# Kernel tuning notes

Hardware: AMD Instinct MI355X
Metric: run time of the kernel (lower is better)

The kernel has to match this reference:

```python
"""Hybrid YOCO-style decoder trunk: short gated convolution layers followed by
forgetting-attention (FoX) layers that all read ONE shared K/V + forget-gate
cache computed from the residual stream after the last short-conv layer.
Every sub-layer is pre-RMSNorm and adaLN-modulated (shift, scale, gate) by a
per-sequence conditioning vector c. Channel mixer: dense squared-ReLU MLP.

Inputs:  x (BATCH, SEQ, D_MODEL) float32, c (BATCH, D_MODEL) float32, weights.
Output:  (BATCH, SEQ, D_MODEL) residual stream after DEPTH layers.
"""
import math
import jax, jax.numpy as jnp
from jax import lax

D_MODEL = 1024
BATCH = 2
SEQ = 8192
DEPTH = 4

N_A = DEPTH // 2
N_B = DEPTH - N_A
N_HEADS = 16
HEAD_DIM = D_MODEL // N_HEADS
D_FF = 4 * D_MODEL
CONV_W = 3
Q_BLOCK = 128
N_MOD = 6
EPS = 1e-6


def rms_norm(x, g):
    xf = x.astype(jnp.float32)
    y = xf * lax.rsqrt(jnp.mean(xf * xf, axis=-1, keepdims=True) + EPS)
    return y.astype(x.dtype) * g


def modulate(h, shift, scale):
    return h * (1 + scale[:, None, :]) + shift[:, None, :]


def short_conv_mixer(h, w_in, conv_w, w_out):
    """y = W_out( Bg * conv3( Cg * xv ) ), [Bg, Cg, xv] = h @ W_in; causal depthwise conv."""
    d = h.shape[-1]
    u = h @ w_in
    b_g, c_g, xv = jnp.split(u, 3, axis=-1)
    z = c_g * xv
    zc = lax.conv_general_dilated(
        z, conv_w[:, None, :],
        window_strides=(1,), padding=[(CONV_W - 1, 0)],
        dimension_numbers=("NWC", "WIO", "NWC"),
        feature_group_count=d)
    return (b_g * zc) @ w_out


def squared_relu_mlp(h, w1, w2):
    a = jax.nn.relu(h @ w1)
    return (a * a) @ w2


def shared_kv(x, kv_norm_g, w_kv, k_norm_g, w_f, b_f):
    """Key/value side of every FoX layer, computed once from the stream.
    Returns k, v (B, S, H, hd) and cumulative log forget F (B, H, S) float32."""
    b, s, d = x.shape
    h = rms_norm(x, kv_norm_g)
    k, v = jnp.split(h @ w_kv, 2, axis=-1)
    k = rms_norm(k.reshape(b, s, N_HEADS, HEAD_DIM), k_norm_g)
    v = v.reshape(b, s, N_HEADS, HEAD_DIM)
    log_f = jax.nn.log_sigmoid((h @ w_f + b_f).astype(jnp.float32))
    F = jnp.cumsum(log_f, axis=1)
    return k, v, jnp.transpose(F, (0, 2, 1))


def fox_mixer(h, q_w, q_norm_g, o_w, k, v, F):
    """Causal softmax attention with logit[t,s] += F[t] - F[s], swept in query blocks."""
    b, s, d = h.shape
    nblk = s // Q_BLOCK
    q = rms_norm((h @ q_w).reshape(b, s, N_HEADS, HEAD_DIM), q_norm_g)
    q_blocks = q.reshape(b, nblk, Q_BLOCK, N_HEADS, HEAD_DIM).transpose(1, 0, 2, 3, 4)
    F_blocks = F.reshape(b, N_HEADS, nblk, Q_BLOCK).transpose(2, 0, 1, 3)
    offsets = jnp.arange(nblk, dtype=jnp.int32) * Q_BLOCK
    key_pos = jnp.arange(s, dtype=jnp.int32)
    scale = 1.0 / math.sqrt(HEAD_DIM)

    def one_block(args):
        qb, Fq, off = args
        logits = jnp.einsum("bqhd,bkhd->bhqk", qb, k).astype(jnp.float32) * scale
        logits = logits + (Fq[..., :, None] - F[..., None, :])
        q_pos = off + jnp.arange(Q_BLOCK, dtype=jnp.int32)
        causal = key_pos[None, :] <= q_pos[:, None]
        logits = jnp.where(causal[None, None], logits, -1e30)
        p = jax.nn.softmax(logits, axis=-1)
        return jnp.einsum("bhqk,bkhd->bqhd", p.astype(v.dtype), v)

    out = lax.map(one_block, (q_blocks, F_blocks, offsets))
    out = out.transpose(1, 0, 2, 3, 4).reshape(b, s, d)
    return out @ o_w


def setup_inputs(seed: int = 0) -> dict:
    key = jax.random.key(seed)
    ks = jax.random.split(key, 24)
    D, H, hd, FF = D_MODEL, N_HEADS, HEAD_DIM, D_FF
    nrm = lambda k, shape, s: jax.random.normal(k, shape, jnp.float32) * s
    gain = lambda k, shape: 1.0 + 0.05 * jax.random.normal(k, shape, jnp.float32)
    return {
        "x": nrm(ks[0], (BATCH, SEQ, D), 1.0),
        "c": nrm(ks[1], (BATCH, D), 1.0),
        "ada_w": nrm(ks[2], (DEPTH, D, N_MOD * D), 0.5 * D ** -0.5),
        "ada_b": nrm(ks[3], (DEPTH, N_MOD * D), 0.1),
        "norm_mix_g": gain(ks[4], (DEPTH, D)),
        "norm_mlp_g": gain(ks[5], (DEPTH, D)),
        "sc_w_in": nrm(ks[6], (N_A, D, 3 * D), D ** -0.5),
        "sc_conv": nrm(ks[7], (N_A, CONV_W, D), CONV_W ** -0.5),
        "sc_w_out": nrm(ks[8], (N_A, D, D), D ** -0.5),
        "kv_norm_g": gain(ks[9], (D,)),
        "w_kv": nrm(ks[10], (D, 2 * D), D ** -0.5),
        "k_norm_g": gain(ks[11], (hd,)),
        "w_f": nrm(ks[12], (D, H), 0.5 * D ** -0.5),
        "b_f": jax.random.uniform(ks[13], (H,), jnp.float32, 1.0, 6.0),
        "q_w": nrm(ks[14], (N_B, D, D), D ** -0.5),
        "q_norm_g": gain(ks[15], (N_B, hd)),
        "o_w": nrm(ks[16], (N_B, D, D), D ** -0.5),
        "mlp_w1": nrm(ks[17], (DEPTH, D, FF), D ** -0.5),
        "mlp_w2": nrm(ks[18], (DEPTH, FF, D), FF ** -0.5),
    }


def reference(x, c, ada_w, ada_b, norm_mix_g, norm_mlp_g, sc_w_in, sc_conv, sc_w_out,
              kv_norm_g, w_kv, k_norm_g, w_f, b_f, q_w, q_norm_g, o_w, mlp_w1, mlp_w2):
    c_act = jax.nn.silu(c)
    k = v = F = None
    for l in range(DEPTH):
        mod = c_act @ ada_w[l] + ada_b[l]
        sh_m, sc_m, g_m, sh_f, sc_f, g_f = jnp.split(mod, N_MOD, axis=-1)
        h = modulate(rms_norm(x, norm_mix_g[l]), sh_m, sc_m)
        if l < N_A:
            y = short_conv_mixer(h, sc_w_in[l], sc_conv[l], sc_w_out[l])
        else:
            i = l - N_A
            y = fox_mixer(h, q_w[i], q_norm_g[i], o_w[i], k, v, F)
        x = x + g_m[:, None, :] * y
        h = modulate(rms_norm(x, norm_mlp_g[l]), sh_f, sc_f)
        x = x + g_f[:, None, :] * squared_relu_mlp(h, mlp_w1[l], mlp_w2[l])
        if l == N_A - 1:
            k, v, F = shared_kv(x, kv_norm_g, w_kv, k_norm_g, w_f, b_f)
    return x
```

## Files before the change

kernel.hip:

```cpp
#include <hip/hip_runtime.h>
#include <cstdio>
#include <cstdint>
namespace pg8 {
#define PG8_LAS __attribute__((address_space(3)))
typedef unsigned short bf16_t;
typedef short bf16x8 __attribute__((ext_vector_type(8)));
typedef float f32x4 __attribute__((ext_vector_type(4)));
typedef unsigned u32x4 __attribute__((ext_vector_type(4)));
constexpr int BM = 256, BK = 64, HALF = 128, HTB = HALF * BK * 2  , STAGE_BYTES = 8 * HTB, NXCD = 8, WGM = 8;

__host__ __device__ __forceinline__ int lds_byte(int r, int c) { const int st = (r >> 4) * 2 + (c >> 5), rr = r & 15, cc = c & 31, ob = rr * 64 + cc * 2; return st * 1024 + (ob ^ (((ob >> 9) & 1) << 5)); }
__host__ __device__ __forceinline__ void stage_rc(int b, int& R, int& C) { const int st = b / 1024, sb = b % 1024, swz = sb ^ (((sb >> 9) & 1) << 5); R = (st >> 1) * 16 + swz / 64; C = (st & 1) * 32 + (swz % 64) / 2; }
__host__ __device__ __forceinline__ int perm32(int rho) { const int n = rho >> 4, i = rho & 15; return 8 * (i >> 2) + 4 * n + (i & 3); }

struct Unit { int pm, pn; };
struct Gemm { const bf16_t* A; const bf16_t* Bt; int M, N, K; };

struct StaticOrder {
    int nM, nN, nwg, G, c;
    __host__ __device__ void init(int M, int N, int G_, int c_) { nM = M / BM; nN = N / BM; nwg = nM * nN; G = G_; c = c_; }
    __host__ __device__ bool next(int i, Unit& u) const {
        const long L = (long)i * G + c; if (L >= nwg) return false;
        int wgid = (int)L; { const int q = nwg / NXCD, r = nwg % NXCD, xcd = wgid % NXCD, off = wgid / NXCD; wgid = (xcd < r ? xcd * (q + 1) : r * (q + 1) + (xcd - r) * q) + off; }
        const int nig = WGM * nN, gid = wgid / nig, fm = gid * WGM, gsz = (nM - fm) < WGM ? (nM - fm) : WGM;
// ... 209 lines not shown
using f32x16=__attribute__((ext_vector_type(16)))float;
using u32x4=__attribute__((ext_vector_type(4)))unsigned;
constexpr int BATCH=2,NHEAD=16,SEQ=8192,D=64,DM=NHEAD*D;
constexpr int NW=8,QBLK=32,QB=QBLK*NW,KVBLK=64,NQB=SEQ/QB;
constexpr int ATTN_PITCH=DM, ATTN_UNIT_ROWS=QB;
__device__ __forceinline__ int crow(int r,int hi){return (r&3)+8*(r>>2)+4*hi;}
#define SBAR() __builtin_amdgcn_sched_barrier(0)
__device__ __forceinline__ void cmask(f32x16&p0,f32x16&p1,int jb,int qrel,int hi){
  const float NEG=-INFINITY; int kb=64*jb+4*hi;
  #pragma unroll
  for(int r=0;r<16;++r){int kv=kb+(r&3)+8*(r>>2); if(kv>qrel)p0[r]=NEG; if(kv+32>qrel)p1[r]=NEG;}
}

constexpr int NSLOT=3, SLOTB=8192;
constexpr int LDS_K=0, LDS_V=NSLOT*SLOTB, LDS_WS=2*NSLOT*SLOTB, LDS_OST=LDS_WS+NW*64*4, LDS_BIAS=LDS_OST+NW*4096, LDS_BYTES=LDS_BIAS+SEQ*4;
constexpr float C2=0.125f*1.4426950408889634f;
__device__ __forceinline__ void glds16(const void*gsrc,unsigned lds_dst){unsigned keep;
  asm volatile("s_mov_b32 %0, m0\n\ts_mov_b32 m0, %2\n\ts_nop 0\n\tglobal_load_lds_dwordx4 %1, off\n\ts_mov_b32 m0, %0":"=&s"(keep):"v"(gsrc),"s"(lds_dst):"memory");}
__device__ __forceinline__ float max3f(float a,float b,float c){float r;asm("v_max3_f32 %0, %1, %2, %3":"=v"(r):"v"(a),"v"(b),"v"(c));return r;}
__device__ __forceinline__ float max2f(float a,float b){float r;asm("v_max_f32_e32 %0, %1, %2":"=v"(r):"v"(a),"v"(b));return r;}
__device__ __forceinline__ float fadd_s(float a,float b){float r;asm("v_add_f32_e32 %0, %1, %2":"=v"(r):"v"(a),"v"(b));return r;}
__device__ __forceinline__ float fsub_s(float a,float b){float r;asm("v_sub_f32_e32 %0, %1, %2":"=v"(r):"v"(a),"v"(b));return r;}
typedef float f32x2_t __attribute__((ext_vector_type(2))); typedef __bf16 bf16x2_t __attribute__((ext_vector_type(2)));
__device__ __forceinline__ unsigned cvtpk_s(float lo,float hi){f32x2_t v={lo,hi};bf16x2_t b=__builtin_convertvector(v,bf16x2_t);return __builtin_bit_cast(unsigned,b);}
#define WAIT_BAR(N) asm volatile("s_waitcnt vmcnt(" #N ") lgkmcnt(0)\n\ts_barrier":::"memory")

__device__ __forceinline__ void qkt(f32x16&p0,f32x16&p1,const char*Kslot,const bf16x8*qr,const f32x16&negm,int r32,int hi){
  const char*kb=Kslot+hi*1024+r32*16;
  #pragma unroll
  for(int d0=0;d0<4;++d0){
    const bf16x8 b0=*reinterpret_cast<const bf16x8*>(kb+d0*2048);
    const bf16x8 b1=*reinterpret_cast<const bf16x8*>(kb+d0*2048+512);
    if(d0==0){p0=__builtin_amdgcn_mfma_f32_32x32x16_bf16(b0,qr[0],negm,0,0,0);p1=__builtin_amdgcn_mfma_f32_32x32x16_bf16(b1,qr[0],negm,0,0,0);}
    else{p0=__builtin_amdgcn_mfma_f32_32x32x16_bf16(b0,qr[d0],p0,0,0,0);p1=__builtin_amdgcn_mfma_f32_32x32x16_bf16(b1,qr[d0],p1,0,0,0);}}
}
typedef __attribute__((address_space(3))) const char* lds_cptr;
typedef short v4i16_t __attribute__((ext_vector_type(4)));
__device__ __forceinline__ void kload8(bf16x8*kf,lds_cptr kp){
  kf[0]=*(const __attribute__((address_space(3))) bf16x8*)(kp);      kf[1]=*(const __attribute__((address_space(3))) bf16x8*)(kp+512);
  kf[2]=*(const __attribute__((address_space(3))) bf16x8*)(kp+2048); kf[3]=*(const __attribute__((address_space(3))) bf16x8*)(kp+2560);
  kf[4]=*(const __attribute__((address_space(3))) bf16x8*)(kp+4096); kf[5]=*(const __attribute__((address_space(3))) bf16x8*)(kp+4608);
  kf[6]=*(const __attribute__((address_space(3))) bf16x8*)(kp+6144); kf[7]=*(const __attribute__((address_space(3))) bf16x8*)(kp+6656);
}
__device__ __forceinline__ void kload2(bf16x8*kf,lds_cptr kp,int j){ kf[2*j]=*(const __attribute__((address_space(3))) bf16x8*)(kp+j*2048); kf[2*j+1]=*(const __attribute__((address_space(3))) bf16x8*)(kp+j*2048+512); }
__device__ __forceinline__ s16x4 vtr(lds_cptr p){ return __builtin_bit_cast(s16x4,__builtin_amdgcn_ds_read_tr16_b64_v4i16((__attribute__((address_space(3))) v4i16_t*)p)); }
__device__ __forceinline__ float rowmax(const f32x16&p0,const f32x16&p1){
  float a=max3f(p0[0],p0[1],p1[0]),b=max3f(p0[2],p0[3],p1[1]);a=max3f(a,p1[2],p1[3]);
  #pragma unroll
  for(int r=4;r<16;r+=4){a=max3f(a,p0[r],p0[r+1]);b=max3f(b,p0[r+2],p0[r+3]);a=max3f(a,p1[r],p1[r+1]);b=max3f(b,p1[r+2],p1[r+3]);}
  const float m=max2f(a,b);
  auto rr=__builtin_amdgcn_permlane32_swap(__float_as_uint(m),__float_as_uint(m),false,false);
  return max2f(__uint_as_float(rr[0]),__uint_as_float(rr[1]));
}
__device__ __forceinline__ void pv(f32x16*o,int vb,bf16x8 pa0,bf16x8 pa1,bf16x8 pa2,bf16x8 pa3){
  #pragma unroll
  for(int d0=0;d0<2;++d0){s16x4 lo[4],hi[4];
    #pragma unroll
    for(int ks=0;ks<4;++ks){
      asm volatile("ds_read_b64_tr_b16 %0,%1 offset:%c2":"=&v"(lo[ks]):"v"(vb),"i"(d0*4096+ks*1024):"memory");
      asm volatile("ds_read_b64_tr_b16 %0,%1 offset:%c2":"=&v"(hi[ks]):"v"(vb),"i"(d0*4096+ks*1024+512):"memory");}
    asm volatile("s_waitcnt lgkmcnt(0)":::"memory");SBAR();
    #define PK(k) (bf16x8){lo[k][0],lo[k][1],lo[k][2],lo[k][3],hi[k][0],hi[k][1],hi[k][2],hi[k][3]}
    o[d0]=__builtin_amdgcn_mfma_f32_32x32x16_bf16(pa0,PK(0),o[d0],0,0,0);
    o[d0]=__builtin_amdgcn_mfma_f32_32x32x16_bf16(pa1,PK(1),o[d0],0,0,0);
    o[d0]=__builtin_amdgcn_mfma_f32_32x32x16_bf16(pa2,PK(2),o[d0],0,0,0);
    o[d0]=__builtin_amdgcn_mfma_f32_32x32x16_bf16(pa3,PK(3),o[d0],0,0,0);
    #undef PK
  }
}

#ifndef ATTN_STORE16
#define ATTN_STORE16(p,v) (*(u32x4*)(p)=(v))
#endif
template<int THRL> __device__ __forceinline__ void attn_unit(int b,int h,int qb,const bf16*Q,const bf16*__restrict__ K,const bf16*__restrict__ V,bf16*O,const float*__restrict__ Fh,char*shm){
  int tid_=threadIdx.x; asm volatile("":"+v"(tid_)); const int tid=tid_,lane=tid&63,r32=lane&31,hi=lane>>5; const int wid=__builtin_amdgcn_readfirstlane(tid>>6);
  const long rowbase=(long)b*SEQ; const int q0=qb*QB;
  const bf16*Qw=Q+(rowbase+q0+wid*QBLK)*DM+h*D;
  const bf16*Kh=K+rowbase*DM+h*D,*Vh=V+rowbase*DM+h*D;
  const unsigned lds0=(unsigned)(uintptr_t)shm;
  float*wsf=(float*)(shm+LDS_WS)+wid*64;
  const bf16*ksrc=Kh+(long)lane*DM+wid*8;
  const bf16*vsrc=Vh+(long)(16*(wid&3)+(lane>>2))*DM+(wid>>2)*32+(lane&3)*8;
  const unsigned kdst=lds0+LDS_K+wid*1024, vdst=lds0+LDS_V+wid*1024;
  #define DMA_K(t,slot) glds16(ksrc+(long)(t)*KVBLK*DM,(unsigned)__builtin_amdgcn_readfirstlane(kdst+(slot)))
  #define DMA_V(t,slot) glds16(vsrc+(long)(t)*KVBLK*DM,(unsigned)__builtin_amdgcn_readfirstlane(vdst+(slot)))
  const int vb0=(int)(lds0+LDS_V)+((lane>>4)&1)*32+(lane&3)*8+(4*hi+((lane&15)>>2))*64;
  const char*Kbase=shm+LDS_K; bf16x8 kf[8];
  const lds_cptr shm3=(lds_cptr)shm; const lds_cptr kp0=shm3+LDS_K+hi*1024+r32*16; const lds_cptr vp0=shm3+LDS_V+((lane>>4)&1)*32+(lane&3)*8+(4*hi+((lane&15)>>2))*64;
  const int NT=(q0+QB)/KVBLK;
  typedef float f32x4b __attribute__((ext_vector_type(4)));
  __attribute__((address_space(3))) float* biasL=(__attribute__((address_space(3))) float*)((__attribute__((address_space(3))) char*)shm+LDS_BIAS);
  const float fref=Fh[q0]; f32x4b bvv[4];
  int tid_o=tid; asm volatile("":"+v"(tid_o));
  #pragma unroll
  for(int k=0;k<4;++k){const int idx=(k*512+tid_o)*4; bvv[k]=(f32x4b){0.f,0.f,0.f,0.f}; if(idx<NT*KVBLK)bvv[k]=*reinterpret_cast<const f32x4b*>(Fh+idx);}
  DMA_K(0,0);DMA_V(0,0);DMA_K(1,SLOTB);
  bf16x8 qr[4];
  #pragma unroll
  for(int d0=0;d0<4;++d0)qr[d0]=*reinterpret_cast<const bf16x8*>(&Qw[(long)r32*DM+d0*16+hi*8]);
  float mhat=0.f,l_reg=0.f;f32x16 o[2];o[0]=f32x16{};o[1]=f32x16{};const f32x16 zero16=f32x16{};
  const int qrel=wid*QBLK+r32;
  #define CMASK(P0,P1,t) do{int jb_=(t)-(NT-4); if(jb_>=0)cmask(P0,P1,jb_,qrel,hi);}while(0)
  bool resc=false;
  #define START(P0,P1) do{ const float rm=rowmax(P0,P1); resc=false; \
    { const float dl=rm; mhat=fadd_s(mhat,dl); \
      _Pragma("unroll") for(int r=0;r<16;++r){P0[r]=fsub_s(P0[r],dl);P1[r]=fsub_s(P1[r],dl);} \
      } \
    _Pragma("unroll") for(int r=0;r<16;++r)P0[r]=__builtin_amdgcn_exp2f(P0[r]); }while(0)
  #define RESC() do{ if(resc){ asm volatile("s_waitcnt lgkmcnt(0)":::"memory"); \
      _Pragma("unroll") for(int d_=0;d_<2;++d_) _Pragma("unroll") for(int r=0;r<16;++r)o[d_][r]*=wsf[crow(r,hi)]; } }while(0)
  f32x16 pA0,pA1,pB0,pB1;
  int sl_prev=0,sl_cur=0,sl_next=SLOTB;
  #define ROT() do{sl_prev=sl_cur;sl_cur=sl_next;sl_next=(sl_next==(NSLOT-1)*SLOTB)?0:sl_next+SLOTB;}while(0)
  DMA_K(2,2*SLOTB);
  #pragma unroll
  for(int k=0;k<4;++k){const int idx=(k*512+tid_o)*4; if(idx<NT*KVBLK)*reinterpret_cast<__attribute__((address_space(3))) f32x4b*>(biasL+idx)=(fref-bvv[k])*1.4426950408889634f;}
  #define BIAS(P0,P1,t) do{ const __attribute__((address_space(3))) f32x4b* bp_=reinterpret_cast<const __attribute__((address_space(3))) f32x4b*>(biasL+(t)*KVBLK+4*hi); \
    _Pragma("unroll") for(int g_=0;g_<4;++g_){ const f32x4b b0_=bp_[2*g_], b1_=bp_[2*g_+8]; \
      _Pragma("unroll") for(int i_=0;i_<4;++i_){ P0[4*g_+i_]+=b0_[i_]; P1[4*g_+i_]+=b1_[i_]; } } }while(0)
  #define BIASM(P0,P1,t) do{ const __attribute__((address_space(3))) f32x4b* bp_=reinterpret_cast<const __attribute__((address_space(3))) f32x4b*>(biasL+(t)*KVBLK+4*hi); \
    _Pragma("unroll") for(int g_=0;g_<4;++g_){ const f32x4b b0_=bp_[2*g_], b1_=bp_[2*g_+8]; \
      _Pragma("unroll") for(int i_=0;i_<4;++i_){ P0[4*g_+i_]=b0_[i_]-mhat; P1[4*g_+i_]=b1_[i_]-mhat; } } }while(0)
  WAIT_BAR(3);
  qkt(pA0,pA1,Kbase,qr,zero16,r32,hi);asm volatile("s_nop 15\n\ts_nop 7":"+v"(pA0),"+v"(pA1));BIAS(pA0,pA1,0);CMASK(pA0,pA1,0);
  START(pA0,pA1);
  _Pragma("unroll") for(int r=0;r<16;++r)pA1[r]=__builtin_amdgcn_exp2f(pA1[r]);
  WAIT_BAR(0);
  DMA_K(3,0);DMA_V(1,SLOTB);
  ROT();
  kload8(kf,kp0+sl_cur);
  WAIT_BAR(2);
  s16x4 vlo[8],vhi[8]; u32x4 pw0,pw1,pw2,pw3;
  #define PKW(P,B) cvtpk_s(P[B],P[B+1])
  #define PAF(k) __builtin_bit_cast(bf16x8,pw##k)
  #define VFR(i) (bf16x8){vlo[i][0],vlo[i][1],vlo[i][2],vlo[i][3],vhi[i][0],vhi[i][1],vhi[i][2],vhi[i][3]}
  #define PIN(x) asm volatile("":"+v"(x))
  #define MX3(a,b,c) __builtin_fmaxf(__builtin_fmaxf((a),(b)),(c))
  #define GAPA(MF,A0,A1,A2,A3,W0,W1,PW) do{ MF; sacc+=A0; sacc+=A1; sacc+=A2; sacc+=A3; PIN(sacc); W0; W1; PIN(PW); SBAR(); }while(0)
  #define EX(v) __builtin_amdgcn_exp2f(v)
  #define GAPB(MF,X,B) do{ MF; X[B]=EX(X[B]); X[B+1]=EX(X[B+1]); X[B+2]=EX(X[B+2]); X[B+3]=EX(X[B+3]); PIN(X); SBAR(); }while(0)
  #define VRD(i) do{ vlo[i]=vtr(vp_+(((i)>>2)*4096+((i)&3)*1024)); vhi[i]=vtr(vp_+(((i)>>2)*4096+((i)&3)*1024+512)); }while(0)
  #define KRD(G,j) do{ if(G){ kload2(kf,kp0+sl_next,j); SBAR(); } }while(0)
  #define STEP(C0,C1,P0,P1,t,GK,GV,GL) do{ BIASM(C0,C1,t); SBAR(); \
    const lds_cptr vp_=vp0+sl_prev; \
    VRD(0); SBAR(); float sacc=(P0[0]+P0[1]); \
    GAPA(C0=__builtin_amdgcn_mfma_f32_32x32x16_bf16(kf[0],qr[0],C0,0,0,0), P0[2],P0[3],P0[4],P0[5],     pw0[0]=PKW(P0,0), pw0[1]=PKW(P0,2), pw0); \
    VRD(4); SBAR(); GAPA(C1=__builtin_amdgcn_mfma_f32_32x32x16_bf16(kf[1],qr[0],C1,0,0,0), P0[6],P0[7],P0[8],P0[9],     pw0[2]=PKW(P0,4), pw0[3]=PKW(P0,6), pw0); \
    VRD(1); SBAR(); GAPA(C0=__builtin_amdgcn_mfma_f32_32x32x16_bf16(kf[2],qr[1],C0,0,0,0),   P0[10],P0[11],P0[12],P0[13], pw1[0]=PKW(P0,8), pw1[1]=PKW(P0,10), pw1); \
    VRD(5); SBAR(); GAPA(C1=__builtin_amdgcn_mfma_f32_32x32x16_bf16(kf[3],qr[1],C1,0,0,0),   P0[14],P0[15],P1[0],P1[1],   pw1[2]=PKW(P0,12),pw1[3]=PKW(P0,14), pw1); \
    VRD(2); SBAR(); GAPA(C0=__builtin_amdgcn_mfma_f32_32x32x16_bf16(kf[4],qr[2],C0,0,0,0),   P1[2],P1[3],P1[4],P1[5],     pw2[0]=PKW(P1,0), pw2[1]=PKW(P1,2), pw2); \
    VRD(6); SBAR(); GAPA(C1=__builtin_amdgcn_mfma_f32_32x32x16_bf16(kf[5],qr[2],C1,0,0,0),   P1[6],P1[7],P1[8],P1[9],     pw2[2]=PKW(P1,4), pw2[3]=PKW(P1,6), pw2); \
    VRD(3); SBAR(); GAPA(C0=__builtin_amdgcn_mfma_f32_32x32x16_bf16(kf[6],qr[3],C0,0,0,0),   P1[10],P1[11],P1[12],P1[13], pw3[0]=PKW(P1,8), pw3[1]=PKW(P1,10), pw3); \
    VRD(7); SBAR(); GAPA(C1=__builtin_amdgcn_mfma_f32_32x32x16_bf16(kf[7],qr[3],C1,0,0,0),   P1[14],P1[15],0.f,0.f,       pw3[2]=PKW(P1,12),pw3[3]=PKW(P1,14), pw3); \
    l_reg+=sacc; \
    if(GK){DMA_K((t)+3,sl_cur);} if(GV){DMA_V((t)+1,sl_next);} \
    CMASK(C0,C1,t); \
    { float a=MX3(C0[0],C0[1],C1[0]),b=MX3(C0[2],C0[3],C1[1]); a=MX3(a,C1[2],C1[3]); \
      _Pragma("unroll") for(int r=4;r<16;r+=4){a=MX3(a,C0[r],C0[r+1]);b=MX3(b,C0[r+2],C0[r+3]);a=MX3(a,C1[r],C1[r+1]);b=MX3(b,C1[r+2],C1[r+3]);} \
      float rm=__builtin_fmaxf(a,b); { auto rr=__builtin_amdgcn_permlane32_swap(__float_as_uint(rm),__float_as_uint(rm),false,false); rm=__builtin_fmaxf(__uint_as_float(rr[0]),__uint_as_float(rr[1])); } \
      resc=false; \
      if(__builtin_expect(__any(rm>(float)THRL),0)){ const float dl=__builtin_fmaxf(rm,0.f); mhat+=dl; \
        _Pragma("unroll") for(int r=0;r<16;++r){C0[r]-=dl;C1[r]-=dl;} \
        const float f=__builtin_amdgcn_exp2f(-dl); l_reg*=f; if(hi==0)wsf[r32]=f; resc=true; } } \
    SBAR(); \
    GAPB(o[0]=__builtin_amdgcn_mfma_f32_32x32x16_bf16(PAF(0),VFR(0),o[0],0,0,0), C0,0); \
    GAPB(o[1]=__builtin_amdgcn_mfma_f32_32x32x16_bf16(PAF(0),VFR(4),o[1],0,0,0), C0,4); \
    KRD(GL,0); GAPB(o[0]=__builtin_amdgcn_mfma_f32_32x32x16_bf16(PAF(1),VFR(1),o[0],0,0,0), C0,8); \
    KRD(GL,1); GAPB(o[1]=__builtin_amdgcn_mfma_f32_32x32x16_bf16(PAF(1),VFR(5),o[1],0,0,0), C0,12); \
    KRD(GL,2); GAPB(o[0]=__builtin_amdgcn_mfma_f32_32x32x16_bf16(PAF(2),VFR(2),o[0],0,0,0), C1,0); \
    KRD(GL,3); GAPB(o[1]=__builtin_amdgcn_mfma_f32_32x32x16_bf16(PAF(2),VFR(6),o[1],0,0,0), C1,4); \
    GAPB(o[0]=__builtin_amdgcn_mfma_f32_32x32x16_bf16(PAF(3),VFR(3),o[0],0,0,0), C1,8); \
    GAPB(o[1]=__builtin_amdgcn_mfma_f32_32x32x16_bf16(PAF(3),VFR(7),o[1],0,0,0), C1,12); \
    }while(0)
  int t=1;
  #undef CMASK
  #define CMASK(P0,P1,t) do{}while(0)
  for(;t+5<NT;t+=2){
    STEP(pB0,pB1,pA0,pA1,t,true,true,true);     WAIT_BAR(2); RESC(); ROT();
    STEP(pA0,pA1,pB0,pB1,t+1,true,true,true);   WAIT_BAR(2); RESC(); ROT();
  }
  #undef CMASK
  #define CMASK(P0,P1,t) do{int jb_=(t)-(NT-4); if(jb_>=0)cmask(P0,P1,jb_,qrel,hi);}while(0)
  #define ENDW(tt) do{ if((tt)+3<NT){WAIT_BAR(2);} else if((tt)+2<NT){WAIT_BAR(1);} else {WAIT_BAR(0);} }while(0)
  for(;t+1<NT;t+=2){
    STEP(pB0,pB1,pA0,pA1,t,(t+3<NT),(t+1<NT),(t+1<NT));       ENDW(t);   RESC(); ROT();
    STEP(pA0,pA1,pB0,pB1,t+1,(t+4<NT),(t+2<NT),(t+2<NT));     ENDW(t+1); RESC(); ROT();
  }
  STEP(pB0,pB1,pA0,pA1,NT-1,false,false,false); RESC();
  { float sacc=pB0[0]+pB0[1]; _Pragma("unroll") for(int r=2;r<16;++r)sacc+=pB0[r]; _Pragma("unroll") for(int r=0;r<16;++r)sacc+=pB1[r]; l_reg+=sacc;
    pw0=(u32x4){PKW(pB0,0),PKW(pB0,2),PKW(pB0,4),PKW(pB0,6)};pw1=(u32x4){PKW(pB0,8),PKW(pB0,10),PKW(pB0,12),PKW(pB0,14)};pw2=(u32x4){PKW(pB1,0),PKW(pB1,2),PKW(pB1,4),PKW(pB1,6)};pw3=(u32x4){PKW(pB1,8),PKW(pB1,10),PKW(pB1,12),PKW(pB1,14)};
    SBAR(); pv(o,vb0+sl_cur,PAF(0),PAF(1),PAF(2),PAF(3)); }
  #undef PKW
  #undef PAF
  #undef VFR
  #undef PIN
  #undef MX3
  #undef GAPA
  #undef GAPB
  #undef EX
  #undef VRD
  #undef KRD
  #undef STEP
  #undef ENDW
  {auto rr=__builtin_amdgcn_permlane32_swap(__float_as_uint(l_reg),__float_as_uint(l_reg),false,false);l_reg=__uint_as_float(rr[0])+__uint_as_float(rr[1]);}
  if(hi==0)wsf[32+r32]=l_reg;asm volatile("s_waitcnt lgkmcnt(0)":::"memory");
  float rli[16];
  #pragma unroll
  for(int r=0;r<16;++r)rli[r]=__builtin_amdgcn_rcpf(wsf[32+crow(r,hi)]);
  bf16*Ow=O+(rowbase+q0+wid*QBLK)*DM+h*D;
  { bf16*stg=(bf16*)(shm+LDS_OST)+wid*2048;
    #pragma unroll
    for(int r=0;r<16;++r){const int orow=crow(r,hi);
      #pragma unroll
      for(int d0=0;d0<2;++d0)stg[orow*64+d0*32+r32]=__float2bfloat16(o[d0][r]*rli[r]);}
    asm volatile("s_waitcnt lgkmcnt(0)":::"memory");
    #pragma unroll
    for(int i=0;i<4;++i){const int row=i*8+(lane>>3),ch=lane&7; const u32x4 v=*(const u32x4*)(stg+row*64+ch*8); ATTN_STORE16(Ow+(long)row*DM+ch*8,v);} }
  asm volatile("s_waitcnt lgkmcnt(0)\n\ts_barrier":::"memory");
  #undef BIAS
  #undef BIASM
  #undef DMA_K
  #undef DMA_V
  #undef CMASK
  #undef START
  #undef RESC
  #undef ROT
}
constexpr int ATTN_LDS_BYTES=LDS_BYTES;
struct AttnTensors { const bf16* Q; const bf16* K; const bf16* V; bf16* O; const float* F; };
struct AttnUnit { int bh; int qb; };
struct StaticOrder {
  int vcu;
  __device__ __forceinline__ explicit StaticOrder(int grid,int block):vcu((block%8)*(grid/8)+block/8){}
  __device__ __forceinline__ bool next(int i,AttnUnit&u)const{ if(i>=4)return false; const int s=vcu&7; u.bh=vcu>>3; u.qb=(i==0)?s:(i==1)?15-s:(i==2)?16+s:31-s; return true; }
  __device__ __forceinline__ void a_ready(const AttnUnit&)const{}
  __device__ __forceinline__ void done(const AttnUnit&)const{}
};
template<class Sched,int THRL=8> __device__ __forceinline__ void attn_phase(char*lds,const AttnTensors&T,const Sched&S){
  AttnUnit u;
  for(int i=0;S.next(i,u);++i){ S.a_ready(u); attn_unit<THRL>(u.bh/NHEAD,u.bh%NHEAD,u.qb,T.Q,T.K,T.V,T.O,T.F+(long)u.bh*SEQ,lds); S.done(u); }
}
#undef SBAR
#undef WAIT_BAR
}
#include <hip/hip_cooperative_groups.h>
namespace cg = cooperative_groups;
constexpr int NWAVES = 8;
constexpr int BATCH = 2, T = 8192, D = 1024, H = 16, HD = 64, FF = 4096;
constexpr int M = BATCH * T;
constexpr float EPS = 1e-6f;
constexpr int MODW = 6 * D;
constexpr size_t MiB = 1u << 20;
constexpr size_t WS_MOD = 1 * MiB, WS_LOGF = 2 * MiB, WS_FB = 3 * MiB, WS_WIN = 4 * MiB, WS_WOUT = 16 * MiB, WS_WKV = 20 * MiB, WS_WQ = 24 * MiB, WS_WO = 28 * MiB,
                 WS_W1 = 32 * MiB, WS_W2 = 64 * MiB, WS_XN = 96 * MiB, WS_K = 128 * MiB, WS_V = 160 * MiB, WS_H = 192 * MiB, WS_U = WS_H, WS_G = WS_H + 96 * MiB,
                 WS_QO = WS_H, WS_XNKV = WS_H + 32 * MiB, WS_END = 320 * MiB;
constexpr int RING_BYTES = 131072, LDS_BYTES = 147456, LDSCTL_OFF = RING_BYTES;
constexpr size_t WS_CTL = 0, CTL_ZERO_BYTES = 16384;
#define LAS __attribute__((address_space(3)))
typedef unsigned short bf16;
typedef unsigned v4u __attribute__((ext_vector_type(4)));
typedef unsigned v2u __attribute__((ext_vector_type(2)));
typedef float f32x4 __attribute__((ext_vector_type(4)));
#define LDS_WAIT() asm volatile("s_waitcnt lgkmcnt(0)" ::: "memory")
__device__ __forceinline__ unsigned f2bf(float f) { unsigned u = __builtin_bit_cast(unsigned, f); return (u + 0x7fffu + ((u >> 16) & 1u)) >> 16; }
__device__ __forceinline__ unsigned pk2(float lo, float hi) { return f2bf(lo) | (f2bf(hi) << 16); }
__device__ __forceinline__ float bflo(unsigned u) { return __builtin_bit_cast(float, u << 16); }
__device__ __forceinline__ float bfhi(unsigned u) { return __builtin_bit_cast(float, u & 0xffff0000u); }
__device__ __forceinline__ float wave_sum(float v) {
#pragma unroll
    for (int o = 1; o < 64; o <<= 1) v += __shfl_xor(v, o);
// ... 150 lines not shown
        for (int e = 0; e < 8; ++e) { w0[e] = cw[c0 + e]; w1[e] = cw[1024 + c0 + e]; w2[e] = cw[2048 + c0 + e]; z1[e] = 0.f; z2[e] = 0.f; }
        if ((r0 & (T - 1)) != 0) {
            const v4u ca = *(const v4u*)(U + (size_t)(r0 - 2) * 3072 + 1024 + c0), xa = *(const v4u*)(U + (size_t)(r0 - 2) * 3072 + 2048 + c0);
            const v4u cb = *(const v4u*)(U + (size_t)(r0 - 1) * 3072 + 1024 + c0), xb = *(const v4u*)(U + (size_t)(r0 - 1) * 3072 + 2048 + c0);
#pragma unroll
            for (int e = 0; e < 4; ++e) { z2[2 * e] = bflo(ca[e]) * bflo(xa[e]); z2[2 * e + 1] = bfhi(ca[e]) * bfhi(xa[e]); z1[2 * e] = bflo(cb[e]) * bflo(xb[e]); z1[2 * e + 1] = bfhi(cb[e]) * bfhi(xb[e]); }
        }
#pragma unroll 4
        for (int i = 0; i < 16; ++i) {
            const bf16* up = U + (size_t)(r0 + i) * 3072 + c0;
            const v4u bg = *(const v4u*)up, cv = *(const v4u*)(up + 1024), xv = *(const v4u*)(up + 2048);
            float o[8];
#pragma unroll
            for (int e = 0; e < 4; ++e) {
                const float za = bflo(cv[e]) * bflo(xv[e]), zb = bfhi(cv[e]) * bfhi(xv[e]);
                o[2 * e] = bflo(bg[e]) * (w0[2 * e] * z2[2 * e] + w1[2 * e] * z1[2 * e] + w2[2 * e] * za);
                o[2 * e + 1] = bfhi(bg[e]) * (w0[2 * e + 1] * z2[2 * e + 1] + w1[2 * e + 1] * z1[2 * e + 1] + w2[2 * e + 1] * zb);
                z2[2 * e] = z1[2 * e]; z2[2 * e + 1] = z1[2 * e + 1]; z1[2 * e] = za; z1[2 * e + 1] = zb;
            }
            v4u w; w.x = pk2(o[0], o[1]); w.y = pk2(o[2], o[3]); w.z = pk2(o[4], o[5]); w.w = pk2(o[6], o[7]);
            *(v4u*)(G + (size_t)(r0 + i) * 1024 + c0) = w;
        }
    }
}
__device__ __forceinline__ void scan_seq(const float* logf, float* FB, int seq, int lane) {
    const int b = seq >> 4, h = seq & 15; float carry = 0.f;
    for (int ch = 0; ch < T / 64; ++ch) {
        const int t = ch * 64 + lane;
        float v = logf[((size_t)b * T + t) * 16 + h];
#pragma unroll
        for (int o = 1; o < 64; o <<= 1) { const float u = __shfl_up(v, o); if (lane >= o) v += u; }
        v += carry;
        FB[(size_t)seq * T + t] = v;
        carry = __shfl(v, 63);
    }
}

#ifndef EN_PRO
#define EN_PRO 1
#endif
#ifndef EN_NORM
#define EN_NORM 1
#endif
#ifndef EN_NORMKV
#define EN_NORMKV 1
#endif
#ifndef EN_GBF
#define EN_GBF 1
#endif
#ifndef EN_GRES
#define EN_GRES 1
#endif
#ifndef EN_GHN
#define EN_GHN 1
#endif
#ifndef EN_CONV
#define EN_CONV 1
#endif
#ifndef EN_ATTN
#define EN_ATTN 1
#endif
#ifndef PROBE
#define PROBE 0
#endif
struct Args { const float* in[19]; float* out; unsigned char* ws; int use_cg; int pad; };
enum { I_X = 0, I_C, I_ADAW, I_ADAB, I_GMIX, I_GMLP, I_WIN, I_CONV, I_WOUT, I_KVG, I_WKV, I_KNG, I_WF, I_BF, I_QW, I_QNG, I_OW, I_W1, I_W2 };
enum { OP_PRO = 0, OP_NORM, OP_NORMKV, OP_GEMM_BF, OP_GEMM_RES, OP_GEMM_HN, OP_CONV, OP_ATTN };
constexpr int NOPS = 30;

__global__ void __launch_bounds__(NWAVES * 64, 2) yoco_fwd(Args args) {
    extern __shared__ __attribute__((aligned(16))) unsigned char lds[];
    cg::grid_group grid = cg::this_grid();
    LAS unsigned char* L = (LAS unsigned char*)lds;
    unsigned char* ws = args.ws;
    float* mod = (float*)(ws + WS_MOD); float* logf = (float*)(ws + WS_LOGF); float* FBp = (float*)(ws + WS_FB);
    bf16* XN = (bf16*)(ws + WS_XN); bf16* KB = (bf16*)(ws + WS_K); bf16* VB = (bf16*)(ws + WS_V); bf16* HB = (bf16*)(ws + WS_H); bf16* UB = (bf16*)(ws + WS_U); bf16* GB = (bf16*)(ws + WS_G);
    bf16* QO = (bf16*)(ws + WS_QO); bf16* XNKV = (bf16*)(ws + WS_XNKV);
    float* out = args.out; const float* xin = args.in[I_X];
    for (int u = threadIdx.x; u < (LDS_BYTES - LDSCTL_OFF) / 4; u += NWAVES * 64) ((LAS unsigned*)(L + LDSCTL_OFF))[u] = 0u;
    __syncthreads();
    const XcdBarrier bar = xcd_barrier_post((unsigned*)(ws + WS_CTL), (volatile LAS unsigned*)(L + LDSCTL_OFF));
    const int use_cg = args.use_cg;

    for (int op = 0; op < NOPS; ++op) {
        int tid_ = threadIdx.x, bx_ = blockIdx.x; asm volatile("" : "+v"(tid_), "+s"(bx_));
        const int tid = tid_, lane = tid & 63, wave = __builtin_amdgcn_readfirstlane(tid >> 6);
        const int G = gridDim.x, bx = bx_;
        const int vcu = (G % 8 == 0) ? (bx % 8) * (G / 8) + bx / 8 : bx;
        const int gw = vcu * NWAVES + wave, NGW = G * NWAVES;
        int kind, l = 0, sub = 0;
        if (op == 0) kind = OP_PRO;
        else if (op == 1) { kind = OP_NORM; l = 0; sub = -1; }
        else if (op < 16) { l = (op - 2) / 7; sub = (op - 2) % 7; kind = sub == 0 ? OP_GEMM_BF : sub == 1 ? OP_CONV : sub == 2 ? OP_GEMM_RES : sub == 3 ? OP_NORM : sub == 4 ? OP_GEMM_BF : sub == 5 ? OP_GEMM_RES : (l == 0 ? OP_NORM : OP_NORMKV); }
        else if (op == 16) { kind = OP_GEMM_HN; l = 1; sub = 7; }
        else { l = 2 + (op - 17) / 7; sub = (op - 17) % 7; kind = sub == 0 ? OP_GEMM_HN : sub == 1 ? OP_ATTN : sub == 2 ? OP_GEMM_RES : sub == 3 ? OP_NORM : sub == 4 ? OP_GEMM_BF : sub == 5 ? OP_GEMM_RES : OP_NORM; }
        const float* modl = mod + (size_t)l * 2 * MODW;
        int nrep = 1;
#if PROBE == 2
        if (kind == OP_PRO) nrep = 2;
#elif PROBE == 3
        if (kind == OP_NORM || kind == OP_NORMKV || kind == OP_CONV) nrep = 2;
#elif PROBE == 4
        if (kind == OP_GEMM_BF) nrep = 2;
#elif PROBE == 5
        if (kind == OP_GEMM_HN) nrep = 2;
#endif
        for (int rep = 0; rep < nrep; ++rep) {
        if (rep) __syncthreads();

        if (kind == OP_PRO) { if constexpr (EN_PRO) {
            for (int ch = bx; ch < 256; ch += G) mod_gemv(args.in[I_C], args.in[I_ADAW], args.in[I_ADAB], mod, L, ch, tid);
            LAS float* scr = (LAS float*)(L + wave * 16384);
            constexpr int N_IN = 16 * 96, N_SQ = 16 * 32, N_KV = 16 * 64, N_1 = 16 * 128, N_2 = 64 * 32;
            constexpr int NITEMS = 2 * N_IN + 2 * N_SQ + N_KV + 2 * N_SQ + 2 * N_SQ + 4 * N_1 + 4 * N_2;
            for (int it = gw; it < NITEMS; it += NGW) {
                int r = it;
                if (r < 2 * N_IN) { const int li = r / N_IN; transpose_item(args.in[I_WIN] + (size_t)li * D * 3 * D, D, 3 * D, (bf16*)(ws + WS_WIN) + (size_t)li * 3 * D * D, false, scr, r % N_IN, lane); continue; } r -= 2 * N_IN;
                if (r < 2 * N_SQ) { const int li = r / N_SQ; transpose_item(args.in[I_WOUT] + (size_t)li * D * D, D, D, (bf16*)(ws + WS_WOUT) + (size_t)li * D * D, false, scr, r % N_SQ, lane); continue; } r -= 2 * N_SQ;
                if (r < N_KV) { transpose_item(args.in[I_WKV], D, 2 * D, (bf16*)(ws + WS_WKV), true, scr, r, lane); continue; } r -= N_KV;
                if (r < 2 * N_SQ) { const int li = r / N_SQ; transpose_item(args.in[I_QW] + (size_t)li * D * D, D, D, (bf16*)(ws + WS_WQ) + (size_t)li * D * D, true, scr, r % N_SQ, lane); continue; } r -= 2 * N_SQ;
                if (r < 2 * N_SQ) { const int li = r / N_SQ; transpose_item(args.in[I_OW] + (size_t)li * D * D, D, D, (bf16*)(ws + WS_WO) + (size_t)li * D * D, false, scr, r % N_SQ, lane); continue; } r -= 2 * N_SQ;
                if (r < 4 * N_1) { const int li = r / N_1; transpose_item(args.in[I_W1] + (size_t)li * D * FF, D, FF, (bf16*)(ws + WS_W1) + (size_t)li * D * FF, false, scr, r % N_1, lane); continue; } r -= 4 * N_1;
                { const int li = r / N_2; transpose_item(args.in[I_W2] + (size_t)li * D * FF, FF, D, (bf16*)(ws + WS_W2) + (size_t)li * D * FF, false, scr, r % N_2, lane); }
            }
        } } else if (kind == OP_NORM) { if constexpr (EN_NORM) {
            const bool mlp = (sub == 3); const int ln = mlp ? l : (sub == -1 ? 0 : l + 1);
            const float* src = (op == 1) ? xin : out;
            const float* g = (mlp ? args.in[I_GMLP] : args.in[I_GMIX]) + ln * D;
            const float* mm = mod + (size_t)ln * 2 * MODW + (mlp ? 3 * D : 0);
            norm_pass<false>(src, g, mm, mm + D, XN, nullptr, nullptr, nullptr, nullptr, nullptr, gw, NGW, lane);
        } } else if (kind == OP_NORMKV) { if constexpr (EN_NORMKV) {
            LAS float* wfl = (LAS float*)L;
            for (int idx = tid; idx < D * 16; idx += NWAVES * 64) { const int col = idx >> 4, h = idx & 15; const int ln_ = (col & 255) >> 2, i = col & 3, j = col >> 8;
                wfl[(((j * 4 + i) * 4 + (h >> 2)) * 64 + ln_) * 4 + (h & 3)] = args.in[I_WF][idx]; }
            __syncthreads();
            const float* mm = mod + (size_t)2 * 2 * MODW;
            norm_pass<true>(out, args.in[I_GMIX] + 2 * D, mm, mm + D, XN, args.in[I_KVG], XNKV, wfl, args.in[I_BF], logf, gw, NGW, lane);
            __syncthreads();
        } } else if (kind == OP_GEMM_BF) { if constexpr (EN_GBF) {
            pg8::Gemm g; pg8::EpiBf16 E;
            if (sub == 0) { g = pg8::Gemm{XN, (const bf16*)(ws + WS_WIN) + (size_t)l * 3 * D * D, M, 3 * D, D}; E = pg8::EpiBf16{UB, 3 * D, 0}; }
            else { g = pg8::Gemm{XN, (const bf16*)(ws + WS_W1) + (size_t)l * D * FF, M, FF, D}; E = pg8::EpiBf16{HB, FF, 2}; }
            pg8::StaticOrder S; S.init(g.M, g.N, G, bx);
            pg8::gemm_phase<pg8::EpiBf16, pg8::StaticOrder, PG8_ALIGN, PG8_SP2>(L, g, S, E);
        } } else if (kind == OP_GEMM_RES) { if constexpr (EN_GRES) {
            pg8::Gemm g; pg8::EpiRes E;
            if (sub == 2 && l < 2) { g = pg8::Gemm{GB, (const bf16*)(ws + WS_WOUT) + (size_t)l * D * D, M, D, D}; E = pg8::EpiRes{l == 0 ? xin : out, out, modl + 2 * D}; }
            else if (sub == 2) { g = pg8::Gemm{QO, (const bf16*)(ws + WS_WO) + (size_t)(l - 2) * D * D, M, D, D}; E = pg8::EpiRes{out, out, modl + 2 * D}; }
            else { g = pg8::Gemm{HB, (const bf16*)(ws + WS_W2) + (size_t)l * D * FF, M, D, FF}; E = pg8::EpiRes{out, out, modl + 5 * D}; }
            pg8::StaticOrder S; S.init(g.M, g.N, G, bx);
            pg8::gemm_phase<pg8::EpiRes, pg8::StaticOrder, PG8_ALIGN, PG8_SP2>(L, g, S, E);
        } } else if (kind == OP_GEMM_HN) { if constexpr (EN_GHN) {
            pg8::Gemm g; pg8::EpiHeadNorm E;
            if (sub == 7) {
                if (bx < 4) scan_seq(logf, FBp, bx * 8 + wave, lane);
                g = pg8::Gemm{XNKV, (const bf16*)(ws + WS_WKV), M, 2 * D, D}; E = pg8::EpiHeadNorm{KB, VB, 4, args.in[I_KNG], 1.0f, EPS};
            } else { g = pg8::Gemm{XN, (const bf16*)(ws + WS_WQ) + (size_t)(l - 2) * D * D, M, D, D}; E = pg8::EpiHeadNorm{QO, QO, 4, args.in[I_QNG] + (l - 2) * HD, attn_body::C2, EPS}; }
            pg8::StaticOrder S; S.init(g.M, g.N, G, bx);
            pg8::gemm_phase<pg8::EpiHeadNorm, pg8::StaticOrder, PG8_ALIGN, PG8_SP2>(L, g, S, E);
        } } else if (kind == OP_CONV) { if constexpr (EN_CONV) {
            conv_pass(UB, args.in[I_CONV] + (size_t)l * 3 * D, GB, bx * (NWAVES * 64) + tid, G * NWAVES * 64);
        } } else { if constexpr (EN_ATTN) {
            const attn_body::AttnTensors AT{(const attn_body::bf16*)QO, (const attn_body::bf16*)KB, (const attn_body::bf16*)VB, (attn_body::bf16*)QO, FBp};
            const attn_body::StaticOrder S(G, bx);
            attn_body::attn_phase<attn_body::StaticOrder>((char*)lds, AT, S);
        } }
        }
        if (op + 1 < NOPS) { if (use_cg) grid.sync(); else xcd_barrier(bar); }
#if PROBE == 1
        if (op + 1 < NOPS) xcd_barrier(bar);
#endif
    }
}

extern "C" void kernel_launch(void* const* d_in, const int* in_sizes, int n_in, void* d_out, int out_size, void* d_ws, size_t ws_size, hipStream_t stream) {
    static int grid = 0;
    if (grid == 0) {
        if (n_in != 19 || in_sizes[0] != M * D || out_size != M * D || ws_size < WS_END) { fprintf(stderr, "kernel_launch: unexpected shapes (n_in %d, in0 %d, out %d, ws %zu); nothing launched\n", n_in, n_in > 0 ? in_sizes[0] : -1, out_size, ws_size); grid = -1; return; }
        int dev = 0, cus = 0, per_cu = 0;
        if (hipGetDevice(&dev) != hipSuccess || hipDeviceGetAttribute(&cus, hipDeviceAttributeMultiprocessorCount, dev) != hipSuccess) { grid = -1; return; }
        if (hipFuncSetAttribute((const void*)yoco_fwd, hipFuncAttributeMaxDynamicSharedMemorySize, LDS_BYTES) != hipSuccess) { fprintf(stderr, "kernel_launch: hipFuncSetAttribute failed\n"); grid = -1; return; }
        if (hipOccupancyMaxActiveBlocksPerMultiprocessor(&per_cu, (const void*)yoco_fwd, NWAVES * 64, LDS_BYTES) != hipSuccess || per_cu < 1) { fprintf(stderr, "kernel_launch: occupancy query says %d blocks per CU\n", per_cu); per_cu = 1; }
        (void)hipGetLastError();
        grid = cus;
        if (grid != 256) fprintf(stderr, "kernel_launch: %d CUs; the attention unit order is written for 256\n", grid);
    }
    if (grid < 0) return;
    if (hipMemsetAsync((char*)d_ws + WS_CTL, 0, CTL_ZERO_BYTES, stream) != hipSuccess) { fprintf(stderr, "kernel_launch: memset of the barrier words failed\n"); return; }
    Args a{};
    for (int i = 0; i < 19; ++i) a.in[i] = (const float*)d_in[i];
    a.out = (float*)d_out; a.ws = (unsigned char*)d_ws;
    void* kargs[] = {&a};
    const hipError_t e = hipLaunchCooperativeKernel((const void*)yoco_fwd, dim3(grid), dim3(NWAVES * 64), kargs, LDS_BYTES, stream);
    if (e != hipSuccess) fprintf(stderr, "kernel_launch: cooperative launch failed: %s (grid %d)\n", hipGetErrorString(e), grid);
}
```

Before: 2.783 ms.

## Sweep attention KV blocks in reverse order and write output to separate buffer

The attention inner loop now visits key/value blocks from the diagonal backward (NT-1-t), so the causal-masked blocks come first. This lets the running max settle early and rescaling becomes rarer, and the initial max is clamped at -64. Bias loading for the next block is moved into the exp phase. Attention output now goes to GB instead of overwriting Q in place, and the probe replay logic is restructured. These changes alter the softmax pipeline ordering and could shift numerics or register pressure.

```diff
diff --git a/kernel.hip b/kernel.hip
--- a/kernel.hip
+++ b/kernel.hip
@@ -315,8 +315,8 @@
   const bf16*ksrc=Kh+(long)lane*DM+wid*8;
   const bf16*vsrc=Vh+(long)(16*(wid&3)+(lane>>2))*DM+(wid>>2)*32+(lane&3)*8;
   const unsigned kdst=lds0+LDS_K+wid*1024, vdst=lds0+LDS_V+wid*1024;
-  #define DMA_K(t,slot) glds16(ksrc+(long)(t)*KVBLK*DM,(unsigned)__builtin_amdgcn_readfirstlane(kdst+(slot)))
-  #define DMA_V(t,slot) glds16(vsrc+(long)(t)*KVBLK*DM,(unsigned)__builtin_amdgcn_readfirstlane(vdst+(slot)))
+  #define DMA_K(t,slot) glds16(ksrc+(long)(NT-1-(t))*KVBLK*DM,(unsigned)__builtin_amdgcn_readfirstlane(kdst+(slot)))
+  #define DMA_V(t,slot) glds16(vsrc+(long)(NT-1-(t))*KVBLK*DM,(unsigned)__builtin_amdgcn_readfirstlane(vdst+(slot)))
   const int vb0=(int)(lds0+LDS_V)+((lane>>4)&1)*32+(lane&3)*8+(4*hi+((lane&15)>>2))*64;
   const char*Kbase=shm+LDS_K; bf16x8 kf[8];
   const lds_cptr shm3=(lds_cptr)shm; const lds_cptr kp0=shm3+LDS_K+hi*1024+r32*16; const lds_cptr vp0=shm3+LDS_V+((lane>>4)&1)*32+(lane&3)*8+(4*hi+((lane&15)>>2))*64;
@@ -333,9 +333,9 @@
   for(int d0=0;d0<4;++d0)qr[d0]=*reinterpret_cast<const bf16x8*>(&Qw[(long)r32*DM+d0*16+hi*8]);
   float mhat=0.f,l_reg=0.f;f32x16 o[2];o[0]=f32x16{};o[1]=f32x16{};const f32x16 zero16=f32x16{};
   const int qrel=wid*QBLK+r32;
-  #define CMASK(P0,P1,t) do{int jb_=(t)-(NT-4); if(jb_>=0)cmask(P0,P1,jb_,qrel,hi);}while(0)
+  #define CMASK(P0,P1,t) do{int jb_=3-(t); if(jb_>=0)cmask(P0,P1,jb_,qrel,hi);}while(0)
   bool resc=false;
-  #define START(P0,P1) do{ const float rm=rowmax(P0,P1); resc=false; \
+  #define START(P0,P1) do{ const float rm=__builtin_fmaxf(rowmax(P0,P1),-64.f); resc=false; \
     { const float dl=rm; mhat=fadd_s(mhat,dl); \
       _Pragma("unroll") for(int r=0;r<16;++r){P0[r]=fsub_s(P0[r],dl);P1[r]=fsub_s(P1[r],dl);} \
       } \
@@ -348,12 +348,16 @@
   DMA_K(2,2*SLOTB);
   #pragma unroll
   for(int k=0;k<4;++k){const int idx=(k*512+tid_o)*4; if(idx<NT*KVBLK)*reinterpret_cast<__attribute__((address_space(3))) f32x4b*>(biasL+idx)=(fref-bvv[k])*1.4426950408889634f;}
-  #define BIAS(P0,P1,t) do{ const __attribute__((address_space(3))) f32x4b* bp_=reinterpret_cast<const __attribute__((address_space(3))) f32x4b*>(biasL+(t)*KVBLK+4*hi); \
+  #define BIAS(P0,P1,t) do{ const __attribute__((address_space(3))) f32x4b* bp_=reinterpret_cast<const __attribute__((address_space(3))) f32x4b*>(biasL+(NT-1-(t))*KVBLK+4*hi); \
     _Pragma("unroll") for(int g_=0;g_<4;++g_){ const f32x4b b0_=bp_[2*g_], b1_=bp_[2*g_+8]; \
       _Pragma("unroll") for(int i_=0;i_<4;++i_){ P0[4*g_+i_]+=b0_[i_]; P1[4*g_+i_]+=b1_[i_]; } } }while(0)
-  #define BIASM(P0,P1,t) do{ const __attribute__((address_space(3))) f32x4b* bp_=reinterpret_cast<const __attribute__((address_space(3))) f32x4b*>(biasL+(t)*KVBLK+4*hi); \
+  #define BIASM(P0,P1,t) do{ const __attribute__((address_space(3))) f32x4b* bp_=reinterpret_cast<const __attribute__((address_space(3))) f32x4b*>(biasL+(NT-1-(t))*KVBLK+4*hi); \
     _Pragma("unroll") for(int g_=0;g_<4;++g_){ const f32x4b b0_=bp_[2*g_], b1_=bp_[2*g_+8]; \
       _Pragma("unroll") for(int i_=0;i_<4;++i_){ P0[4*g_+i_]=b0_[i_]-mhat; P1[4*g_+i_]=b1_[i_]-mhat; } } }while(0)
+    \
+  #define BIASLD(P0,P1,t) do{ const __attribute__((address_space(3))) f32x4b* bp_=reinterpret_cast<const __attribute__((address_space(3))) f32x4b*>(biasL+(NT-1-(t))*KVBLK+4*hi); \
+    _Pragma("unroll") for(int g_=0;g_<4;++g_){ const f32x4b b0_=bp_[2*g_], b1_=bp_[2*g_+8]; \
+      _Pragma("unroll") for(int i_=0;i_<4;++i_){ P0[4*g_+i_]=b0_[i_]; P1[4*g_+i_]=b1_[i_]; } } }while(0)
   WAIT_BAR(3);
   qkt(pA0,pA1,Kbase,qr,zero16,r32,hi);asm volatile("s_nop 15\n\ts_nop 7":"+v"(pA0),"+v"(pA1));BIAS(pA0,pA1,0);CMASK(pA0,pA1,0);
   START(pA0,pA1);
@@ -371,10 +375,10 @@
   #define MX3(a,b,c) __builtin_fmaxf(__builtin_fmaxf((a),(b)),(c))
   #define GAPA(MF,A0,A1,A2,A3,W0,W1,PW) do{ MF; sacc+=A0; sacc+=A1; sacc+=A2; sacc+=A3; PIN(sacc); W0; W1; PIN(PW); SBAR(); }while(0)
   #define EX(v) __builtin_amdgcn_exp2f(v)
-  #define GAPB(MF,X,B) do{ MF; X[B]=EX(X[B]); X[B+1]=EX(X[B+1]); X[B+2]=EX(X[B+2]); X[B+3]=EX(X[B+3]); PIN(X); SBAR(); }while(0)
+  #define GAPB(MF,X,B,Y,BY) do{ MF; X[B]=EX(X[B]); X[B+1]=EX(X[B+1]); X[B+2]=EX(X[B+2]); X[B+3]=EX(X[B+3]); PIN(X); Y[BY]-=mhat; Y[BY+1]-=mhat; Y[BY+2]-=mhat; Y[BY+3]-=mhat; PIN(Y); SBAR(); }while(0)
   #define VRD(i) do{ vlo[i]=vtr(vp_+(((i)>>2)*4096+((i)&3)*1024)); vhi[i]=vtr(vp_+(((i)>>2)*4096+((i)&3)*1024+512)); }while(0)
   #define KRD(G,j) do{ if(G){ kload2(kf,kp0+sl_next,j); SBAR(); } }while(0)
-  #define STEP(C0,C1,P0,P1,t,GK,GV,GL) do{ BIASM(C0,C1,t); SBAR(); \
+  #define STEP(C0,C1,P0,P1,t,GK,GV,GL) do{ SBAR(); \
     const lds_cptr vp_=vp0+sl_prev; \
     VRD(0); SBAR(); float sacc=(P0[0]+P0[1]); \
     GAPA(C0=__builtin_amdgcn_mfma_f32_32x32x16_bf16(kf[0],qr[0],C0,0,0,0), P0[2],P0[3],P0[4],P0[5],     pw0[0]=PKW(P0,0), pw0[1]=PKW(P0,2), pw0); \
@@ -395,30 +399,36 @@
       if(__builtin_expect(__any(rm>(float)THRL),0)){ const float dl=__builtin_fmaxf(rm,0.f); mhat+=dl; \
         _Pragma("unroll") for(int r=0;r<16;++r){C0[r]-=dl;C1[r]-=dl;} \
         const float f=__builtin_amdgcn_exp2f(-dl); l_reg*=f; if(hi==0)wsf[r32]=f; resc=true; } } \
+    if(GL){BIASLD(P0,P1,(t)+1);} \
     SBAR(); \
-    GAPB(o[0]=__builtin_amdgcn_mfma_f32_32x32x16_bf16(PAF(0),VFR(0),o[0],0,0,0), C0,0); \
-    GAPB(o[1]=__builtin_amdgcn_mfma_f32_32x32x16_bf16(PAF(0),VFR(4),o[1],0,0,0), C0,4); \
-    KRD(GL,0); GAPB(o[0]=__builtin_amdgcn_mfma_f32_32x32x16_bf16(PAF(1),VFR(1),o[0],0,0,0), C0,8); \
-    KRD(GL,1); GAPB(o[1]=__builtin_amdgcn_mfma_f32_32x32x16_bf16(PAF(1),VFR(5),o[1],0,0,0), C0,12); \
-    KRD(GL,2); GAPB(o[0]=__builtin_amdgcn_mfma_f32_32x32x16_bf16(PAF(2),VFR(2),o[0],0,0,0), C1,0); \
-    KRD(GL,3); GAPB(o[1]=__builtin_amdgcn_mfma_f32_32x32x16_bf16(PAF(2),VFR(6),o[1],0,0,0), C1,4); \
-    GAPB(o[0]=__builtin_amdgcn_mfma_f32_32x32x16_bf16(PAF(3),VFR(3),o[0],0,0,0), C1,8); \
-    GAPB(o[1]=__builtin_amdgcn_mfma_f32_32x32x16_bf16(PAF(3),VFR(7),o[1],0,0,0), C1,12); \
+    GAPB(o[0]=__builtin_amdgcn_mfma_f32_32x32x16_bf16(PAF(0),VFR(0),o[0],0,0,0), C0,0, P0,0); \
+    GAPB(o[1]=__builtin_amdgcn_mfma_f32_32x32x16_bf16(PAF(0),VFR(4),o[1],0,0,0), C0,4, P1,0); \
+    KRD(GL,0); GAPB(o[0]=__builtin_amdgcn_mfma_f32_32x32x16_bf16(PAF(1),VFR(1),o[0],0,0,0), C0,8, P0,4); \
+    KRD(GL,1); GAPB(o[1]=__builtin_amdgcn_mfma_f32_32x32x16_bf16(PAF(1),VFR(5),o[1],0,0,0), C0,12, P1,4); \
+    KRD(GL,2); GAPB(o[0]=__builtin_amdgcn_mfma_f32_32x32x16_bf16(PAF(2),VFR(2),o[0],0,0,0), C1,0, P0,8); \
+    KRD(GL,3); GAPB(o[1]=__builtin_amdgcn_mfma_f32_32x32x16_bf16(PAF(2),VFR(6),o[1],0,0,0), C1,4, P1,8); \
+    GAPB(o[0]=__builtin_amdgcn_mfma_f32_32x32x16_bf16(PAF(3),VFR(3),o[0],0,0,0), C1,8, P0,12); \
+    GAPB(o[1]=__builtin_amdgcn_mfma_f32_32x32x16_bf16(PAF(3),VFR(7),o[1],0,0,0), C1,12, P1,12); \
     }while(0)
   int t=1;
+  BIASM(pB0,pB1,1);
+  #define ENDW(tt) do{ if((tt)+3<NT){WAIT_BAR(2);} else if((tt)+2<NT){WAIT_BAR(1);} else {WAIT_BAR(0);} }while(0)
+  for(int hp_=0;hp_<2&&t+1<NT;++hp_,t+=2){
+    STEP(pB0,pB1,pA0,pA1,t,(t+3<NT),(t+1<NT),(t+1<NT));       ENDW(t);   RESC(); ROT();
+    STEP(pA0,pA1,pB0,pB1,t+1,(t+4<NT),(t+2<NT),(t+2<NT));     ENDW(t+1); RESC(); ROT();
+  }
   #undef CMASK
   #define CMASK(P0,P1,t) do{}while(0)
   for(;t+5<NT;t+=2){
     STEP(pB0,pB1,pA0,pA1,t,true,true,true);     WAIT_BAR(2); RESC(); ROT();
     STEP(pA0,pA1,pB0,pB1,t+1,true,true,true);   WAIT_BAR(2); RESC(); ROT();
   }
-  #undef CMASK
-  #define CMASK(P0,P1,t) do{int jb_=(t)-(NT-4); if(jb_>=0)cmask(P0,P1,jb_,qrel,hi);}while(0)
-  #define ENDW(tt) do{ if((tt)+3<NT){WAIT_BAR(2);} else if((tt)+2<NT){WAIT_BAR(1);} else {WAIT_BAR(0);} }while(0)
   for(;t+1<NT;t+=2){
     STEP(pB0,pB1,pA0,pA1,t,(t+3<NT),(t+1<NT),(t+1<NT));       ENDW(t);   RESC(); ROT();
     STEP(pA0,pA1,pB0,pB1,t+1,(t+4<NT),(t+2<NT),(t+2<NT));     ENDW(t+1); RESC(); ROT();
   }
+  #undef CMASK
+  #define CMASK(P0,P1,t) do{int jb_=3-(t); if(jb_>=0)cmask(P0,P1,jb_,qrel,hi);}while(0)
   STEP(pB0,pB1,pA0,pA1,NT-1,false,false,false); RESC();
   { float sacc=pB0[0]+pB0[1]; _Pragma("unroll") for(int r=2;r<16;++r)sacc+=pB0[r]; _Pragma("unroll") for(int r=0;r<16;++r)sacc+=pB1[r]; l_reg+=sacc;
     pw0=(u32x4){PKW(pB0,0),PKW(pB0,2),PKW(pB0,4),PKW(pB0,6)};pw1=(u32x4){PKW(pB0,8),PKW(pB0,10),PKW(pB0,12),PKW(pB0,14)};pw2=(u32x4){PKW(pB1,0),PKW(pB1,2),PKW(pB1,4),PKW(pB1,6)};pw3=(u32x4){PKW(pB1,8),PKW(pB1,10),PKW(pB1,12),PKW(pB1,14)};
@@ -735,7 +745,11 @@
     const XcdBarrier bar = xcd_barrier_post((unsigned*)(ws + WS_CTL), (volatile LAS unsigned*)(L + LDSCTL_OFF));
     const int use_cg = args.use_cg;
 
+#if PROBE >= 2
+    for (int opi = 0; opi < 2 * NOPS; ++opi) { const int op = opi >> 1;
+#else
     for (int op = 0; op < NOPS; ++op) {
+#endif
         int tid_ = threadIdx.x, bx_ = blockIdx.x; asm volatile("" : "+v"(tid_), "+s"(bx_));
         const int tid = tid_, lane = tid & 63, wave = __builtin_amdgcn_readfirstlane(tid >> 6);
         const int G = gridDim.x, bx = bx_;
@@ -748,18 +762,17 @@
         else if (op == 16) { kind = OP_GEMM_HN; l = 1; sub = 7; }
         else { l = 2 + (op - 17) / 7; sub = (op - 17) % 7; kind = sub == 0 ? OP_GEMM_HN : sub == 1 ? OP_ATTN : sub == 2 ? OP_GEMM_RES : sub == 3 ? OP_NORM : sub == 4 ? OP_GEMM_BF : sub == 5 ? OP_GEMM_RES : OP_NORM; }
         const float* modl = mod + (size_t)l * 2 * MODW;
-        int nrep = 1;
 #if PROBE == 2
-        if (kind == OP_PRO) nrep = 2;
+        if ((opi & 1) && kind != OP_PRO) continue;
 #elif PROBE == 3
-        if (kind == OP_NORM || kind == OP_NORMKV || kind == OP_CONV) nrep = 2;
+        if ((opi & 1) && !(kind == OP_NORM || kind == OP_NORMKV || kind == OP_CONV)) continue;
 #elif PROBE == 4
-        if (kind == OP_GEMM_BF) nrep = 2;
+        if ((opi & 1) && kind != OP_GEMM_BF) continue;
 #elif PROBE == 5
-        if (kind == OP_GEMM_HN) nrep = 2;
-#endif
-        for (int rep = 0; rep < nrep; ++rep) {
-        if (rep) __syncthreads();
+        if ((opi & 1) && kind != OP_GEMM_HN) continue;
+#elif PROBE == 6
+        if ((opi & 1) && kind != OP_ATTN) continue;
+#endif
 
         if (kind == OP_PRO) { if constexpr (EN_PRO) {
             for (int ch = bx; ch < 256; ch += G) mod_gemv(args.in[I_C], args.in[I_ADAW], args.in[I_ADAB], mod, L, ch, tid);
@@ -799,7 +812,7 @@
         } } else if (kind == OP_GEMM_RES) { if constexpr (EN_GRES) {
             pg8::Gemm g; pg8::EpiRes E;
             if (sub == 2 && l < 2) { g = pg8::Gemm{GB, (const bf16*)(ws + WS_WOUT) + (size_t)l * D * D, M, D, D}; E = pg8::EpiRes{l == 0 ? xin : out, out, modl + 2 * D}; }
-            else if (sub == 2) { g = pg8::Gemm{QO, (const bf16*)(ws + WS_WO) + (size_t)(l - 2) * D * D, M, D, D}; E = pg8::EpiRes{out, out, modl + 2 * D}; }
+            else if (sub == 2) { g = pg8::Gemm{GB, (const bf16*)(ws + WS_WO) + (size_t)(l - 2) * D * D, M, D, D}; E = pg8::EpiRes{out, out, modl + 2 * D}; }
             else { g = pg8::Gemm{HB, (const bf16*)(ws + WS_W2) + (size_t)l * D * FF, M, D, FF}; E = pg8::EpiRes{out, out, modl + 5 * D}; }
             pg8::StaticOrder S; S.init(g.M, g.N, G, bx);
             pg8::gemm_phase<pg8::EpiRes, pg8::StaticOrder, PG8_ALIGN, PG8_SP2>(L, g, S, E);
@@ -814,11 +827,10 @@
         } } else if (kind == OP_CONV) { if constexpr (EN_CONV) {
             conv_pass(UB, args.in[I_CONV] + (size_t)l * 3 * D, GB, bx * (NWAVES * 64) + tid, G * NWAVES * 64);
         } } else { if constexpr (EN_ATTN) {
-            const attn_body::AttnTensors AT{(const attn_body::bf16*)QO, (const attn_body::bf16*)KB, (const attn_body::bf16*)VB, (attn_body::bf16*)QO, FBp};
+            const attn_body::AttnTensors AT{(const attn_body::bf16*)QO, (const attn_body::bf16*)KB, (const attn_body::bf16*)VB, (attn_body::bf16*)GB, FBp};
             const attn_body::StaticOrder S(G, bx);
             attn_body::attn_phase<attn_body::StaticOrder>((char*)lds, AT, S);
         } }
-        }
         if (op + 1 < NOPS) { if (use_cg) grid.sync(); else xcd_barrier(bar); }
 #if PROBE == 1
         if (op + 1 < NOPS) xcd_barrier(bar);
```

After: 2.609 ms. 1.07x faster.
